# Performance work log

Measured on AMD Instinct MI355X. Metric: run time of the kernel, lower is better.

The kernel has to match this reference:

```python
"""Interleaved hybrid backbone for a flow-matching generator over latent tokens.

Layer i uses token mixer (i mod 2): 0 -> multi-scale pooling mixer (PoolFormer style),
1 -> multi-head latent attention (DeepSeek-V3 style, low-rank q/kv, decoupled 2-D axial
rotary key). Every layer is followed by a dense SwiGLU FFN. Every sub-layer uses sandwich
RMSNorm with adaLN shift/scale/gate from SiLU(c) (latent) or SiLU(c_ctx) (context).
Context tokens are an un-noised prefix through the same weights: they read only context,
while latent tokens read context + latent.

Inputs:  x (BATCH, SEQ, D_MODEL), c (BATCH, D_MODEL), ctx (BATCH, CTX_LEN, D_MODEL),
         c_ctx (D_MODEL,), plus per-layer parameters.
Output:  latent stream (BATCH, SEQ, D_MODEL).
"""
import jax, jax.numpy as jnp
from jax import lax

D_MODEL = 2048
BATCH = 2
SEQ = 8192
DEPTH = 4

GRID_W = 64
CTX_LEN = 256
N_MIXERS = 2
N_POOL_LAYERS = (DEPTH + 1) // 2
N_MLA_LAYERS = DEPTH // 2
POOL_WINDOWS = (2, 4, 8, 16)
POOL_GROUPS = len(POOL_WINDOWS)
POOL_GW = D_MODEL // POOL_GROUPS
N_HEADS = 16
Q_LORA = 512
KV_LORA = 512
QK_NOPE = 128
ROPE_DIM = 64
AXIS_DIM = ROPE_DIM // 2
V_DIM = 128
QK_DIM = QK_NOPE + ROPE_DIM
ATTN_SCALE = QK_DIM ** -0.5
ROPE_BASE = 10000.0
Q_BLOCK = 128
D_FF = ((8 * D_MODEL // 3 + 255) // 256) * 256
RMS_EPS = 1e-6
N_MOD = 6


def rmsnorm(x, g):
    xf = x.astype(jnp.float32)
    xf = xf * lax.rsqrt(jnp.mean(xf * xf, axis=-1, keepdims=True) + RMS_EPS)
    return (xf * g.astype(jnp.float32)).astype(x.dtype)


def modulate(h, shift, scale):
    return h * (1.0 + scale) + shift


def swiglu(u, w1, w3, w2):
    return (jax.nn.silu(u @ w1) * (u @ w3)) @ w2


def axial_rope_tables(L):
    """cos/sin of shape (L, 2, AXIS_DIM//2): axis 0 = row angles, axis 1 = column angles."""
    rows = L // GRID_W
    row = jnp.repeat(jnp.arange(rows, dtype=jnp.float32), GRID_W)
    col = jnp.tile(jnp.arange(GRID_W, dtype=jnp.float32), rows)
    inv = ROPE_BASE ** (-jnp.arange(0, AXIS_DIM, 2, dtype=jnp.float32) / AXIS_DIM)
    ang = jnp.stack([row[:, None] * inv, col[:, None] * inv], axis=1)
    return jnp.cos(ang), jnp.sin(ang)


def apply_axial_rope(x, cos, sin):
    """x: (B, L, [H,] ROPE_DIM); first half of dims rotated by row, second by column."""
    extra = x.ndim - 3
    half = AXIS_DIM // 2
    xs = x.reshape(x.shape[:-1] + (2, 2, half))
    bshape = (cos.shape[0],) + (1,) * extra + (2, half)
    c = cos.reshape(bshape).astype(x.dtype)
    s = sin.reshape(bshape).astype(x.dtype)
    x1, x2 = xs[..., 0, :], xs[..., 1, :]
    out = jnp.stack([x1 * c - x2 * s, x2 * c + x1 * s], axis=-2)
    return out.reshape(x.shape)


def pool_mixer(u, w, scale):
    """Multi-scale centred mean pooling minus identity, per-group linear map, channel scale.
    u: (B, L, D); w: (G, GW, GW); scale: (D,)."""
    B, L, D = u.shape
    t = jnp.arange(L)
    uf = u.astype(jnp.float32)
    csum = jnp.concatenate([jnp.zeros((B, 1, D), jnp.float32), lax.cumsum(uf, axis=1)], axis=1)
    outs = []
    for g, win in enumerate(POOL_WINDOWS):
        lo = jnp.clip(t - win // 2, 0, L)
        hi = jnp.clip(t + win // 2, 0, L)
        cs_g = csum[..., g * POOL_GW:(g + 1) * POOL_GW]
        cnt = (hi - lo).astype(jnp.float32)[None, :, None]
        outs.append((cs_g[:, hi] - cs_g[:, lo]) / cnt - uf[..., g * POOL_GW:(g + 1) * POOL_GW])
    pooled = jnp.stack(outs, axis=2).astype(u.dtype)
    y = jnp.einsum('blgc,gcd->blgd', pooled, w).reshape(B, L, D)
    return y * scale


def mla_queries(u, w_dq, q_norm, w_uq):
    B, L, _ = u.shape
    q = (rmsnorm(u @ w_dq, q_norm) @ w_uq).reshape(B, L, N_HEADS, QK_DIM)
    return q[..., :QK_NOPE], q[..., QK_NOPE:]


def mla_keys_values(u, w_dkv, kv_norm, w_ukv):
    B, L, _ = u.shape
    ckv = u @ w_dkv
    c_kv, k_rope = ckv[..., :KV_LORA], ckv[..., KV_LORA:]
    kv = (rmsnorm(c_kv, kv_norm) @ w_ukv).reshape(B, L, N_HEADS, QK_NOPE + V_DIM)
    return kv[..., :QK_NOPE], k_rope, kv[..., QK_NOPE:]


def attend(q_nope, q_rope, k_nope, k_rope, v):
    """q_*: (B, Q, H, .); k_nope, v: (B, K, H, .); k_rope shared over heads: (B, K, ROPE_DIM)."""
    s = jnp.einsum('bqhd,bkhd->bhqk', q_nope, k_nope) + jnp.einsum('bqhr,bkr->bhqk', q_rope, k_rope)
    p = jax.nn.softmax(s.astype(jnp.float32) * ATTN_SCALE, axis=-1).astype(v.dtype)
    return jnp.einsum('bhqk,bkhd->bqhd', p, v)


def blocked_attention(q_nope, q_rope, k_nope, k_rope, v):
    """Dense bidirectional attention swept over 128-query blocks."""
    B, L = q_nope.shape[:2]
    nb = L // Q_BLOCK

    def blocks(a):
        return jnp.moveaxis(a.reshape((B, nb, Q_BLOCK) + a.shape[2:]), 1, 0)

    out = lax.map(lambda qs: attend(qs[0], qs[1], k_nope, k_rope, v), (blocks(q_nope), blocks(q_rope)))
    return jnp.moveaxis(out, 0, 1).reshape(B, L, N_HEADS * V_DIM)


def mla_mixer(u, uc, cos, sin, w_dqkv, q_norm, w_uq, kv_norm, w_ukv, w_o, ctx_out):
    w_dq, w_dkv = w_dqkv[:, :Q_LORA], w_dqkv[:, Q_LORA:]
    qn, qr = mla_queries(u, w_dq, q_norm, w_uq)
    kn, kr, v = mla_keys_values(u, w_dkv, kv_norm, w_ukv)
    qr = apply_axial_rope(qr, cos, sin)
    kr = apply_axial_rope(kr, cos, sin)
    kn_c, kr_c, v_c = mla_keys_values(uc, w_dkv, kv_norm, w_ukv)
    k_nope = jnp.concatenate([kn_c, kn], axis=1)
    k_rope = jnp.concatenate([kr_c, kr], axis=1)
    vv = jnp.concatenate([v_c, v], axis=1)
    y = blocked_attention(qn, qr, k_nope, k_rope, vv) @ w_o
    yc = None
    if ctx_out:
        B, C = uc.shape[:2]
        qn_c, qr_c = mla_queries(uc, w_dq, q_norm, w_uq)
        yc = attend(qn_c, qr_c, kn_c, kr_c, v_c).reshape(B, C, N_HEADS * V_DIM) @ w_o
    return y, yc


def setup_inputs(seed: int = 0) -> dict:
    key = jax.random.key(seed)
    ks = jax.random.split(key, 18)
    D = D_MODEL

    def nrm(k, shape, scale):
        return jax.random.normal(k, shape, jnp.float32) * scale

    return {
        "x": nrm(ks[0], (BATCH, SEQ, D), 1.0),
        "c": nrm(ks[1], (BATCH, D), 1.0),
        "ctx": nrm(ks[2], (BATCH, CTX_LEN, D), 1.0),
        "c_ctx": nrm(ks[3], (D,), 1.0),
        "ada_w": nrm(ks[4], (DEPTH, D, N_MOD * D), 0.5 * D ** -0.5),
        "ada_b": nrm(ks[5], (DEPTH, N_MOD * D), 0.01),
        "norm_g": 1.0 + nrm(ks[6], (DEPTH, 4, D), 0.05),
        "pool_w": nrm(ks[7], (N_POOL_LAYERS, POOL_GROUPS, POOL_GW, POOL_GW), POOL_GW ** -0.5),
        "pool_scale": 1.0 + nrm(ks[8], (N_POOL_LAYERS, D), 0.1),
        "mla_w_dqkv": nrm(ks[9], (N_MLA_LAYERS, D, Q_LORA + KV_LORA + ROPE_DIM), D ** -0.5),
        "mla_q_norm": 1.0 + nrm(ks[10], (N_MLA_LAYERS, Q_LORA), 0.05),
        "mla_w_uq": nrm(ks[11], (N_MLA_LAYERS, Q_LORA, N_HEADS * QK_DIM), Q_LORA ** -0.5),
        "mla_kv_norm": 1.0 + nrm(ks[12], (N_MLA_LAYERS, KV_LORA), 0.05),
        "mla_w_ukv": nrm(ks[13], (N_MLA_LAYERS, KV_LORA, N_HEADS * (QK_NOPE + V_DIM)), KV_LORA ** -0.5),
        "mla_w_o": nrm(ks[14], (N_MLA_LAYERS, N_HEADS * V_DIM, D), (N_HEADS * V_DIM) ** -0.5),
        "ffn_w1": nrm(ks[15], (DEPTH, D, D_FF), D ** -0.5),
        "ffn_w3": nrm(ks[16], (DEPTH, D, D_FF), D ** -0.5),
        "ffn_w2": nrm(ks[17], (DEPTH, D_FF, D), D_FF ** -0.5),
    }


def reference(x, c, ctx, c_ctx, ada_w, ada_b, norm_g, pool_w, pool_scale, mla_w_dqkv, mla_q_norm,
              mla_w_uq, mla_kv_norm, mla_w_ukv, mla_w_o, ffn_w1, ffn_w3, ffn_w2):
    L = x.shape[1]
    cos, sin = axial_rope_tables(L)
    s_lat = jax.nn.silu(c)[:, None, :]
    s_ctx = jax.nn.silu(c_ctx)[None, None, :]
    h, hc = x, ctx
    for i in range(DEPTH):
        ctx_out = i < DEPTH - 1
        use_pool = i % N_MIXERS == 0
        j = i // N_MIXERS
        mod = jnp.split(s_lat @ ada_w[i] + ada_b[i], N_MOD, axis=-1)
        mod_c = jnp.split(s_ctx @ ada_w[i] + ada_b[i], N_MOD, axis=-1)
        u = modulate(rmsnorm(h, norm_g[i, 0]), mod[0], mod[1])
        if use_pool:
            y = pool_mixer(u, pool_w[j], pool_scale[j])
            if ctx_out:
                uc = modulate(rmsnorm(hc, norm_g[i, 0]), mod_c[0], mod_c[1])
                yc = pool_mixer(uc, pool_w[j], pool_scale[j])
        else:
            uc = modulate(rmsnorm(hc, norm_g[i, 0]), mod_c[0], mod_c[1])
            y, yc = mla_mixer(u, uc, cos, sin, mla_w_dqkv[j], mla_q_norm[j], mla_w_uq[j],
                              mla_kv_norm[j], mla_w_ukv[j], mla_w_o[j], ctx_out)
        h = h + mod[2] * rmsnorm(y, norm_g[i, 1])
        u = modulate(rmsnorm(h, norm_g[i, 2]), mod[3], mod[4])
        h = h + mod[5] * rmsnorm(swiglu(u, ffn_w1[i], ffn_w3[i], ffn_w2[i]), norm_g[i, 3])
        if ctx_out:
            hc = hc + mod_c[2] * rmsnorm(yc, norm_g[i, 1])
            uc = modulate(rmsnorm(hc, norm_g[i, 2]), mod_c[3], mod_c[4])
            hc = hc + mod_c[5] * rmsnorm(swiglu(uc, ffn_w1[i], ffn_w3[i], ffn_w2[i]), norm_g[i, 3])
    return h
```

## Files before the change

kernel.hip:

```cpp
#include <hip/hip_runtime.h>
#include <cstdio>
#include <cstdint>

#ifndef MK_PER_PHASE
#define MK_PER_PHASE 0
#endif

#ifndef PROBE_DBL
#define PROBE_DBL 0
#endif
#define LAS __attribute__((address_space(3)))
#define GAS __attribute__((address_space(1)))
typedef unsigned short bf16_t;
typedef short bf16x8 __attribute__((ext_vector_type(8)));
typedef short s16x4 __attribute__((ext_vector_type(4)));
typedef float f32x4 __attribute__((ext_vector_type(4)));
typedef float f32x2 __attribute__((ext_vector_type(2)));
typedef float f32x16 __attribute__((ext_vector_type(16)));
typedef unsigned u32x4 __attribute__((ext_vector_type(4)));
typedef unsigned u32x2 __attribute__((ext_vector_type(2)));

constexpr int D = 2048, SEQ = 8192, NB = 2, CTXL = 256, TL = NB * SEQ, TC = NB * CTXL, T = TL + TC;
constexpr int DFF = 5632, NH = 16, QKD = 192, NOPE = 128, ROPED = 64, VD = 128, QL = 512, KVL = 512;
constexpr int NDQKV = 1280;
// ... 74 lines not shown
#pragma unroll
        for (int b = 0; b < 2; ++b)
#pragma unroll
            for (int m = 0; m < 4; ++m)
#pragma unroll
                for (int n = 0; n < 2; ++n) acc[a][b][m][n] = (f32x4){0.f, 0.f, 0.f, 0.f};
    bf16x8 At[4][2], B0[2][2], B1[2][2];
    const char* cA = (const char*)g.A + (size_t)cur.pm * tstepA + (size_t)E.a_off(cur.pn) * 2 + (size_t)cur.kt0 * kstep; const char* cB = (const char*)g.Bt + (size_t)cur.pn * tstepB + (size_t)cur.kt0 * kstep;
    PG8_STAGE(PG8_SB(0, 0), cB, voffB); PG8_STAGE(PG8_SB(0, 1), cB + hstepB, voffB); PG8_STAGE(PG8_SA(0, 0), cA, voffA); PG8_STAGE(PG8_SA(0, 1), cA + hstepA, voffA);
    if (wr == 1) PG8_BAR;
    PG8_WAIT_V(2); PG8_BAR;
    PG8_STAGE(PG8_SB(1, 0), cB + kstep, voffB); PG8_STAGE(PG8_SA(1, 0), cA + kstep, voffA); PG8_STAGE(PG8_SB(1, 1), cB + hstepB + kstep, voffB);
    PG8_WAIT_V(6); PG8_BAR;
    for (;;) {
        const bool has_next = S.next(ui + 1, nxt);
        const char* nA = has_next ? (const char*)g.A + (size_t)nxt.pm * tstepA + (size_t)E.a_off(nxt.pn) * 2 + (size_t)nxt.kt0 * kstep : cA; const char* nB = has_next ? (const char*)g.Bt + (size_t)nxt.pn * tstepB + (size_t)nxt.kt0 * kstep : cB;
        const int nt = cur.nkt;
        for (int t = 0; t < nt; t += 2) {
            const bool last = (t == nt - 2);
            const char* a1 = cA + (size_t)(t + 1) * kstep;
            const char* a2 = last ? nA : cA + (size_t)(t + 2) * kstep; const char* b2 = last ? nB : cB + (size_t)(t + 2) * kstep;
            const char* a3 = a2 + kstep; const char* b3 = b2 + kstep;
            PG8_LDB(B0, 0, 0); PG8_LDB(B1, 0, 1); PG8_SCHED; PG8_LDA(At, 0, 0); PG8_STAGE(PG8_SA(1, 1), a1 + hstepA, voffA);
            PG8_WAIT_V(8); PG8_WAIT_L(0); PG8_BAR; PG8_MMA(0, 0, At, B0); PG8_MMA(0, 1, At, B1); PG8_BAR; PG8_SCHED;
            PG8_LDA(At, 0, 1); PG8_STAGE(PG8_SB(0, 0), b2, voffB); PG8_STAGE(PG8_SB(0, 1), b2 + hstepB, voffB); PG8_STAGE(PG8_SA(0, 0), a2, voffA);
            PG8_WAIT_V(8); PG8_WAIT_L(0); PG8_BAR; PG8_MMA(1, 0, At, B0); PG8_MMA(1, 1, At, B1); PG8_BAR; PG8_SCHED;
            PG8_LDB(B0, 1, 0); PG8_LDB(B1, 1, 1); PG8_SCHED; PG8_LDA(At, 1, 0); PG8_STAGE(PG8_SA(0, 1), a2 + hstepA, voffA);
            PG8_WAIT_V(8); PG8_WAIT_L(0); PG8_BAR; PG8_MMA(0, 0, At, B0); PG8_MMA(0, 1, At, B1); PG8_BAR; PG8_SCHED;
            PG8_LDA(At, 1, 1); PG8_STAGE(PG8_SB(1, 0), b3, voffB); PG8_STAGE(PG8_SB(1, 1), b3 + hstepB, voffB); PG8_STAGE(PG8_SA(1, 0), a3, voffA);
            PG8_WAIT_V(8); PG8_WAIT_L(0); PG8_BAR; PG8_MMA(1, 0, At, B0); PG8_MMA(1, 1, At, B1); PG8_BAR; PG8_SCHED;
        }
        if constexpr (ALIGN_EPI) { if (wr == 0) PG8_BAR; }
        E(acc, cur, wr, wc, fr, fq);
        if (!has_next) break;
#pragma unroll
        for (int a = 0; a < 2; ++a)
#pragma unroll
            for (int b = 0; b < 2; ++b)
#pragma unroll
                for (int m = 0; m < 4; ++m)
#pragma unroll
                    for (int n = 0; n < 2; ++n) acc[a][b][m][n] = (f32x4){0.f, 0.f, 0.f, 0.f};
        cur = nxt; cA = nA; cB = nB; ++ui;
        if constexpr (ALIGN_EPI) { if (wr == 1) PG8_BAR; }
    }
    PG8_WAIT_V(0);
    if constexpr (!ALIGN_EPI) { if (wr == 0) PG8_BAR; }
    PG8_BAR;
#undef PG8_SA
#undef PG8_SB
#undef PG8_STAGE
#undef PG8_LDA
#undef PG8_LDB
#undef PG8_MMA
#undef PG8_WAIT_V
#undef PG8_WAIT_L
#undef PG8_BAR
#undef PG8_SCHED
}

struct EpiStore {
    bf16_t* O; int ldc; float* ssq0; float* ssq1; int split0, split1; int a_grp_tiles, a_grp_off;
    __device__ __forceinline__ int a_off(int pn) const { return a_grp_tiles ? (pn / a_grp_tiles) * a_grp_off : 0; }
    __device__ __forceinline__ void operator()(const f32x4 (&acc)[2][2][4][2], const Unit& u, int wr, int wc, int fr, int fq) const {
        const int row0 = u.pm * BM + wr * 64 + fr, col0 = u.pn * BM + wc * 32 + 8 * fq;
        float* ssq = u.pn < split0 ? ssq0 : (u.pn < split1 ? ssq1 : nullptr);
#pragma unroll
        for (int ai = 0; ai < 2; ++ai)
#pragma unroll
            for (int m = 0; m < 4; ++m) { const int row = row0 + ai * HALF + m * 16; bf16_t* rowp = O + (size_t)row * ldc + col0; float s = 0.f;
#pragma unroll
                for (int bj = 0; bj < 2; ++bj) { const f32x4 v0 = acc[ai][bj][m][0], v1 = acc[ai][bj][m][1];
                    s += (v0[0] * v0[0] + v0[1] * v0[1]) + (v0[2] * v0[2] + v0[3] * v0[3]) + (v1[0] * v1[0] + v1[1] * v1[1]) + (v1[2] * v1[2] + v1[3] * v1[3]);
                    u32x4 w; w.x = cvt_pk_bf16(v0[0], v0[1]); w.y = cvt_pk_bf16(v0[2], v0[3]); w.z = cvt_pk_bf16(v1[0], v1[1]); w.w = cvt_pk_bf16(v1[2], v1[3]);
                    *(u32x4*)(rowp + bj * HALF) = w; }
                if (ssq) { s += __shfl_xor(s, 16); s += __shfl_xor(s, 32); if (fq == 0) ssq[(size_t)row * 8 + (u.pn & 1) * 4 + wc] = s; } }
    }
};
struct EpiY {
    bf16_t* O; float* Yp; int ldc, row_split, nsplit_rows; int a_grp_tiles, a_grp_off;
    __device__ __forceinline__ int a_off(int pn) const { return a_grp_tiles ? (pn / a_grp_tiles) * a_grp_off : 0; }
    __device__ __forceinline__ void operator()(const f32x4 (&acc)[2][2][4][2], const Unit& u, int wr, int wc, int fr, int fq) const {
        const int row0 = u.pm * BM + wr * 64 + fr, col0 = u.pn * BM + wc * 32 + 8 * fq;
        if (u.part < 0) {
#pragma unroll
            for (int ai = 0; ai < 2; ++ai)
#pragma unroll
                for (int m = 0; m < 4; ++m) { bf16_t* rowp = O + (size_t)(row0 + ai * HALF + m * 16) * ldc + col0;
#pragma unroll
                    for (int bj = 0; bj < 2; ++bj) { const f32x4 v0 = acc[ai][bj][m][0], v1 = acc[ai][bj][m][1];
                        u32x4 w; w.x = cvt_pk_bf16(v0[0], v0[1]); w.y = cvt_pk_bf16(v0[2], v0[3]); w.z = cvt_pk_bf16(v1[0], v1[1]); w.w = cvt_pk_bf16(v1[2], v1[3]);
                        *(u32x4*)(rowp + bj * HALF) = w; } }
        } else { float* slab = Yp + (size_t)u.part * nsplit_rows * ldc;
#pragma unroll
            for (int ai = 0; ai < 2; ++ai)
#pragma unroll
                for (int m = 0; m < 4; ++m) { float* rowp = slab + (size_t)(row0 + ai * HALF + m * 16 - row_split) * ldc + col0;
#pragma unroll
                    for (int bj = 0; bj < 2; ++bj) { *(f32x4*)(rowp + bj * HALF) = acc[ai][bj][m][0]; *(f32x4*)(rowp + bj * HALF + 4) = acc[ai][bj][m][1]; } }
        }
    }
};
struct EpiSwiGLU {
    bf16_t* O; int ldc;
    __device__ __forceinline__ int a_off(int) const { return 0; }
    __device__ __forceinline__ void operator()(const f32x4 (&acc)[2][2][4][2], const Unit& u, int wr, int wc, int fr, int fq) const {
        const int row0 = u.pm * BM + wr * 64 + fr, col0 = u.pn * HALF + wc * 32 + 8 * fq;
#pragma unroll
        for (int ai = 0; ai < 2; ++ai)
#pragma unroll
            for (int m = 0; m < 4; ++m) { const int row = row0 + ai * HALF + m * 16; float gv[8];
#pragma unroll
                for (int n = 0; n < 2; ++n)
#pragma unroll
                    for (int j = 0; j < 4; ++j) { const float a = acc[ai][0][m][n][j], b = acc[ai][1][m][n][j]; gv[n * 4 + j] = a * __builtin_amdgcn_rcpf(1.f + __expf(-a)) * b; }
                u32x4 w; w.x = cvt_pk_bf16(gv[0], gv[1]); w.y = cvt_pk_bf16(gv[2], gv[3]); w.z = cvt_pk_bf16(gv[4], gv[5]); w.w = cvt_pk_bf16(gv[6], gv[7]);
                *(u32x4*)(O + (size_t)row * ldc + col0) = w; }
    }
};
struct EpiUp {
    bf16_t* Q; bf16_t* KV; const float* ssq_q; const float* ssq_kv;
    __device__ __forceinline__ int a_off(int pn) const { return pn < NQ / BM ? 0 : QL; }
    __device__ __forceinline__ void operator()(const f32x4 (&acc)[2][2][4][2], const Unit& u, int wr, int wc, int fr, int fq) const {
        const bool isq = u.pn < NQ / BM; const int ldc = isq ? NQ : NKV; bf16_t* O = isq ? Q : KV; const float* ssq = isq ? ssq_q : ssq_kv;
        const int row0 = u.pm * BM + wr * 64 + fr, col0 = (isq ? u.pn : u.pn - NQ / BM) * BM + wc * 32 + 8 * fq;
        float rs[2][4];
#pragma unroll
        for (int ai = 0; ai < 2; ++ai)
#pragma unroll
            for (int m = 0; m < 4; ++m) { const int row = row0 + ai * HALF + m * 16;
                const f32x4 sa = *(const f32x4*)(ssq + (size_t)row * 8), sb = *(const f32x4*)(ssq + (size_t)row * 8 + 4);
                rs[ai][m] = __builtin_amdgcn_rsqf((((sa[0] + sa[1]) + (sa[2] + sa[3])) + ((sb[0] + sb[1]) + (sb[2] + sb[3]))) * (1.f / 512.f) + RMS_EPS); }
#pragma unroll
        for (int ai = 0; ai < 2; ++ai)
#pragma unroll
            for (int m = 0; m < 4; ++m) { const int row = row0 + ai * HALF + m * 16; bf16_t* rowp = O + (size_t)row * ldc + col0;
#pragma unroll
                for (int bj = 0; bj < 2; ++bj) { const f32x4 v0 = acc[ai][bj][m][0] * rs[ai][m], v1 = acc[ai][bj][m][1] * rs[ai][m];
                    u32x4 w; w.x = cvt_pk_bf16(v0[0], v0[1]); w.y = cvt_pk_bf16(v0[2], v0[3]); w.z = cvt_pk_bf16(v1[0], v1[1]); w.w = cvt_pk_bf16(v1[2], v1[3]);
                    *(u32x4*)(rowp + bj * HALF) = w; } }
    }
};
}
namespace att {
constexpr int QBLK = 32, KVBLK = 64;
constexpr float SCALE = 0.07216878364870322f;
constexpr float THR = 8.f;
#ifndef ATT_SDEPTH
#define ATT_SDEPTH 1
#endif
constexpr int SDEPTH = ATT_SDEPTH;
constexpr int SHM_V = KVBLK * VD * 2, SHM_K = KVBLK * QKD * 2;
constexpr int LDS_BYTES = 2 * SHM_V + 2 * SHM_K + NWAVES * 64 * 4;
#define KOFF(row, ch) ((row) * 384 + ((((ch) ^ (((row) >> 1) & 7))) << 4))
#define SBAR() __builtin_amdgcn_sched_barrier(0)
__device__ __forceinline__ int crow(int r, int hi) { return (r & 3) + 8 * (r >> 2) + 4 * hi; }

__device__ __forceinline__ void partialSM(f32x16& p0, f32x16& p1, float& m_reg, float& mn, float& alpha) {
    constexpr float C = SCALE * 1.4426950408889634f;
    float pmax = p0[0];
#pragma unroll
    for (int r = 1; r < 16; ++r) pmax = fmaxf(pmax, p0[r]);
#pragma unroll
    for (int r = 0; r < 16; ++r) pmax = fmaxf(pmax, p1[r]);
    { auto rr = __builtin_amdgcn_permlane32_swap(__float_as_uint(pmax), __float_as_uint(pmax), false, false);
      pmax = fmaxf(__uint_as_float(rr[0]), __uint_as_float(rr[1])); }
    if (__builtin_expect(__all(pmax - m_reg <= THR / SCALE), 1)) { mn = m_reg; alpha = 1.f; }
    else { mn = fmaxf(m_reg, pmax); alpha = __builtin_amdgcn_exp2f((m_reg - mn) * C); m_reg = mn; }
    const float mnC = -mn * C;
#pragma unroll
    for (int r = 0; r < 16; ++r) p0[r] = fmaf(p0[r], C, mnC);
#pragma unroll
    for (int r = 0; r < 16; ++r) p1[r] = fmaf(p1[r], C, mnC);
// ... 613 lines not shown
        if (r < N_UQ) { const int j = r / I_UQ, item = r % I_UQ, nblk = NQ / 32, kb = item / nblk, nb = item % nblk;
            tr_item(I.w_uq + (size_t)j * QL * NQ, NQ, kb * 64, nb * 32, WUP + (size_t)j * NUP * 512, 512, nb * 32, I.q_norm + j * QL, nullptr, scr, lane, att::SCALE * 1.4426950408889634f); continue; }
        r -= N_UQ;
        if (r < N_UKV) { const int j = r / I_UKV, item = r % I_UKV, nblk = NKV / 32, kb = item / nblk, nb = item % nblk;
            tr_item(I.w_ukv + (size_t)j * KVL * NKV, NKV, kb * 64, nb * 32, WUP + (size_t)j * NUP * 512, 512, NQ + nb * 32, I.kv_norm + j * KVL, nullptr, scr, lane); continue; }
        r -= N_UKV;
        { const int j = r / I_O, item = r % I_O, nblk = D / 32, kb = item / nblk, nb = item % nblk;
            tr_item(I.w_o + (size_t)j * D * D, D, kb * 64, nb * 32, WO + (size_t)j * D * D, D, nb * 32, nullptr, nullptr, scr, lane); }
    }
    { constexpr int PER = (NDQKV - 1088) * D / 8;
        for (int i = gtid; i < 2 * PER; i += ngt) { const int j = i / PER, q = i % PER; *(u32x4*)(WDQKV + (size_t)j * NDQKV * D + (size_t)1088 * D + (size_t)q * 8) = (u32x4){0u, 0u, 0u, 0u}; } }
    if (gtid < 128 * 16) { const int pos = gtid >> 4, f = gtid & 15; const float inv = powf(10000.f, -(float)(2 * f) / 32.f), ang = (float)pos * inv;
        float* tab = (float*)(ws + WS_ROPE); tab[gtid * 2] = cosf(ang); tab[gtid * 2 + 1] = sinf(ang); }
    { float* MODP = (float*)(ws + WS_G); constexpr int NSTRIP = NMOD / 256, KLEN = D / KSPL;
        for (int task = gw; task < 4 * NSTRIP * KSPL; task += ngw) { const int ks = task % KSPL, st = (task / KSPL) % NSTRIP, l = task / (KSPL * NSTRIP), k0 = ks * KLEN;
            float sv[3][2];
#pragma unroll
            for (int h = 0; h < 2; ++h) { const int k = k0 + h * 64 + lane; const float c0 = I.c[k], c1 = I.c[D + k], c2 = I.c_ctx[k];
                sv[0][h] = c0 / (1.f + __expf(-c0)); sv[1][h] = c1 / (1.f + __expf(-c1)); sv[2][h] = c2 / (1.f + __expf(-c2)); }
            const float* wp = I.ada_w + ((size_t)l * D + k0) * NMOD + st * 256 + lane * 4;
            f32x4 a0 = {0.f, 0.f, 0.f, 0.f}, a1 = a0, a2 = a0;
#pragma unroll
            for (int h = 0; h < 2; ++h)
#pragma unroll 8
                for (int kk = 0; kk < 64; ++kk) { const f32x4 w = __builtin_nontemporal_load((const f32x4*)(wp + (size_t)(h * 64 + kk) * NMOD));
                    a0 += w * __shfl(sv[0][h], kk); a1 += w * __shfl(sv[1][h], kk); a2 += w * __shfl(sv[2][h], kk); }
            float* mp = MODP + (size_t)ks * 12 * NMOD + (size_t)l * 3 * NMOD + st * 256 + lane * 4;
            *(f32x4*)mp = a0; *(f32x4*)(mp + NMOD) = a1; *(f32x4*)(mp + 2 * NMOD) = a2;
        } }
}

struct RN { const float* xin_lat; const float* xin_ctx; const bf16_t* hin; const bf16_t* Y; const float* Yp; int nparts; const float* gate; const float* gY; bf16_t* hout; float* fout;
            const float* gN; const float* shift; const float* scale; bf16_t* U; int nrows; const float* modp; const float* bias; float* mod_out; };
template <bool HAS_Y, bool WRITE_U, bool HIN_F32, bool HOUT_F32, bool MODP_IN = false>
__device__ __forceinline__ void resid_norm(const RN& a, LAS unsigned char* lds, int gw, int ngw, int tid) {
    asm volatile("" : "+v"(tid)); const int lane = tid & 63;
    typedef const GAS char* gcp; typedef GAS char* gp;
    if (MODP_IN) {
        for (int i = (gw * 64 + lane); i < 12 * NMOD / 4; i += ngw * 64) { f32x4 acc = *(const GAS f32x4*)((gcp)a.bias + 16 * ((size_t)(i / (3 * NMOD / 4)) * (NMOD / 4) + i % (NMOD / 4)));
            for (int p = 0; p < KSPL; ++p) acc += *(const GAS f32x4*)((gcp)a.modp + ((size_t)p * 12 * NMOD + (size_t)i * 4) * 4);
            *(GAS f32x4*)((gp)a.mod_out + (size_t)i * 16) = acc; } }
    for (int i = tid; i < 3 * (D / 4); i += NTHREADS) { const int s = i / (D / 4), c4 = i % (D / 4); LAS f32x4* t = (LAS f32x4*)(lds + s * 24576) + c4;
        if (HAS_Y) t[0] = *(const GAS f32x4*)((gcp)(a.gate + (size_t)s * NMOD) + 16 * c4) * *(const GAS f32x4*)((gcp)a.gY + 16 * c4);
        if (WRITE_U) { f32x4 sc, sh;
            if (MODP_IN) { sh = *(const GAS f32x4*)((gcp)a.bias + 16 * c4); sc = *(const GAS f32x4*)((gcp)a.bias + 16 * (D / 4 + c4));
                for (int p = 0; p < KSPL; ++p) { const float* mp = a.modp + (size_t)p * 12 * NMOD + (size_t)s * NMOD; sh += *(const GAS f32x4*)((gcp)mp + 16 * c4); sc += *(const GAS f32x4*)((gcp)mp + 16 * (D / 4 + c4)); } }
            else { sc = *(const GAS f32x4*)((gcp)(a.scale + (size_t)s * NMOD) + 16 * c4); sh = *(const GAS f32x4*)((gcp)(a.shift + (size_t)s * NMOD) + 16 * c4); }
            t[D / 4] = *(const GAS f32x4*)((gcp)a.gN + 16 * c4) * (sc + 1.f); t[2 * (D / 4)] = sh; } }
    __syncthreads();
    const unsigned l16 = (unsigned)lane * 16u, l8 = (unsigned)lane * 8u;
    const int nrows = a.nrows, nparts = a.nparts;
#define LDF4(base, j) (*(const GAS f32x4*)((gcp)(base) + l16 + 1024u * (j)))
#define LDB4(base, j) (*(const GAS u32x2*)((gcp)(base) + l8 + 512u * (j)))
#define UNPK(w) ((f32x4){bf_lo((w).x), bf_hi((w).x), bf_lo((w).y), bf_hi((w).y)})
#define RN_LOAD(hf, hw, yw, r) do { \
        if (HIN_F32) { const float* hp_ = (r) < TL ? a.xin_lat + (size_t)(r) * D : a.xin_ctx + (size_t)((r) - TL) * D; _Pragma("unroll") for (int j = 0; j < 8; ++j) hf[j] = LDF4(hp_, j); } \
        else { const bf16_t* hp_ = a.hin + (size_t)(r) * D; _Pragma("unroll") for (int j = 0; j < 8; ++j) hw[j] = LDB4(hp_, j); } \
        if (HAS_Y && !((r) >= TL && nparts > 0)) { const bf16_t* yr_ = a.Y + (size_t)(r) * D; _Pragma("unroll") for (int j = 0; j < 8; ++j) yw[j] = LDB4(yr_, j); } } while (0)
#define RN_PROC(hf, hw, yw, r) do { const int s_ = (r) < SEQ ? 0 : ((r) < TL ? 1 : 2); const LAS f32x4* tb_ = (const LAS f32x4*)(lds + s_ * 24576) + lane; f32x4 h[8]; \
        _Pragma("unroll") for (int j = 0; j < 8; ++j) h[j] = HIN_F32 ? hf[j] : UNPK(hw[j]); \
        if (HAS_Y) { f32x4 y[8]; float sy = 0.f; \
            if ((r) >= TL && nparts > 0) { _Pragma("unroll") for (int j = 0; j < 8; ++j) y[j] = (f32x4){0.f, 0.f, 0.f, 0.f}; \
                for (int p = 0; p < nparts; ++p) { const float* yp_ = a.Yp + ((size_t)p * TC + ((r) - TL)) * D; _Pragma("unroll") for (int j = 0; j < 8; ++j) y[j] += LDF4(yp_, j); } } \
            else { _Pragma("unroll") for (int j = 0; j < 8; ++j) y[j] = UNPK(yw[j]); } \
            _Pragma("unroll") for (int j = 0; j < 8; ++j) sy += (y[j][0] * y[j][0] + y[j][1] * y[j][1]) + (y[j][2] * y[j][2] + y[j][3] * y[j][3]); \
            const float rs_ = __builtin_amdgcn_rsqf(wave_sum(sy) * (1.f / D) + RMS_EPS); \
            _Pragma("unroll") for (int j = 0; j < 8; ++j) h[j] += tb_[64 * j] * (y[j] * rs_); } \
        if (HOUT_F32) { float* op_ = a.fout + (size_t)(r) * D; _Pragma("unroll") for (int j = 0; j < 8; ++j) *(GAS f32x4*)((gp)op_ + l16 + 1024u * j) = h[j]; } \
        else if (a.hout) { bf16_t* op_ = a.hout + (size_t)(r) * D; _Pragma("unroll") for (int j = 0; j < 8; ++j) { u32x2 w; w.x = cvt_pk_bf16(h[j][0], h[j][1]); w.y = cvt_pk_bf16(h[j][2], h[j][3]); *(GAS u32x2*)((gp)op_ + l8 + 512u * j) = w; } } \
        if (WRITE_U) { float ss = 0.f; \
            _Pragma("unroll") for (int j = 0; j < 8; ++j) ss += (h[j][0] * h[j][0] + h[j][1] * h[j][1]) + (h[j][2] * h[j][2] + h[j][3] * h[j][3]); \
            const float rstd_ = __builtin_amdgcn_rsqf(wave_sum(ss) * (1.f / D) + RMS_EPS); bf16_t* ur_ = a.U + (size_t)(r) * D; \
            _Pragma("unroll") for (int j = 0; j < 8; ++j) { const f32x4 u = (h[j] * rstd_) * tb_[D / 4 + 64 * j] + tb_[2 * (D / 4) + 64 * j]; u32x2 w; w.x = cvt_pk_bf16(u[0], u[1]); w.y = cvt_pk_bf16(u[2], u[3]); \
                *(GAS u32x2*)((gp)ur_ + l8 + 512u * j) = w; } } } while (0)
    f32x4 hfA[8], hfB[8]; u32x2 hwA[8], hwB[8], ywA[8], ywB[8];
    int r = gw;
    if (r < nrows) RN_LOAD(hfA, hwA, ywA, r);
    while (r < nrows) {
        int rn = r + ngw;
        if (rn < nrows) RN_LOAD(hfB, hwB, ywB, rn);
        RN_PROC(hfA, hwA, ywA, r);
        r = rn; if (r >= nrows) break;
        rn = r + ngw;
        if (rn < nrows) RN_LOAD(hfA, hwA, ywA, rn);
        RN_PROC(hfB, hwB, ywB, r);
        r = rn;
    }
#undef LDF4
#undef LDB4
#undef UNPK
#undef RN_LOAD
#undef RN_PROC
    __syncthreads();
}

// ... 73 lines not shown
#if MK_PER_PHASE
    const int lo = args.ph_lo, hi = args.ph_hi;
#else
    constexpr int lo = 0, hi = N_PHASES;
#endif
    const bool use_bar = (hi - lo) > 1;
    XcdBarrier bar; bar.bar = (unsigned*)(ws + WS_CTL) + CW_BAR; bar.x = 0; bar.st = MISC + 8;
    if (use_bar) bar = xcd_barrier_post((unsigned*)(ws + WS_CTL) + CW_BAR, MISC + 8);
#define IN(k) (lo <= (k) && (k) < hi)
#if PROBE_DBL == 9
#define PHASE_END(k) do { if (hi > (k) + 1) { xcd_barrier(bar); xcd_barrier(bar); } } while (0)
#else
#define PHASE_END(k) do { if (hi > (k) + 1) xcd_barrier(bar); } while (0)
#endif
#define SITE() int tid = threadIdx.x, G = G0, bid = bid0; asm volatile("" : "+v"(tid), "+s"(G), "+s"(bid)); const int lane = tid & 63, wave = __builtin_amdgcn_readfirstlane(tid >> 6), gw = bid * NWAVES + wave, gtid = bid * NTHREADS + tid, ngw = G * NWAVES, ngt = G * NTHREADS; \
               (void)lane; (void)gw; (void)gtid; (void)ngw; (void)ngt; const __attribute__((address_space(4))) char* kp_ = (const __attribute__((address_space(4))) char*)__builtin_amdgcn_kernarg_segment_ptr(); asm volatile("" : "+s"(kp_)); \
               unsigned char* wsl = *(unsigned char* const __attribute__((address_space(4)))*)(kp_ + 19 * 8); asm volatile("" : "+s"(wsl))
#define KIN(k) (*(const float* const __attribute__((address_space(4)))*)(kp_ + (k) * 8))
#define KOUT() (*(float* const __attribute__((address_space(4)))*)(kp_ + 18 * 8))
#define WP(type, off) ((type*)(wsl + (off)))

    if (EN_P0 && IN(0)) { SITE();
        In I; I.x = KIN(0); I.c = KIN(1); I.ctx = KIN(2); I.c_ctx = KIN(3); I.ada_w = KIN(4); I.ada_b = KIN(5); I.norm_g = KIN(6); I.pool_w = KIN(7);
        I.pool_scale = KIN(8); I.w_dqkv = KIN(9); I.q_norm = KIN(10); I.w_uq = KIN(11); I.kv_norm = KIN(12); I.w_ukv = KIN(13); I.w_o = KIN(14); I.w1 = KIN(15); I.w3 = KIN(16); I.w2 = KIN(17);
        prologue(I, wsl, lds, gw, ngw, wave, lane, gtid, ngt); PHASE_END(0); }
    if (EN_P1 && IN(1)) { SITE();
        RN a; a.xin_lat = KIN(0); a.xin_ctx = KIN(2); a.hin = nullptr; a.Y = nullptr; a.Yp = nullptr; a.nparts = 0; a.gate = nullptr; a.gY = nullptr; a.hout = nullptr; a.fout = nullptr;
        a.gN = KIN(6); a.shift = nullptr; a.scale = nullptr; a.U = WP(bf16_t, WS_U); a.nrows = T; a.modp = WP(const float, WS_G); a.bias = KIN(5); a.mod_out = WP(float, WS_MOD);
        resid_norm<false, true, true, false, true>(a, lds, gw, ngw, tid); PHASE_END(1); }

    for (int L = 0; L < 4; ++L) {
        const int base = 2 + 8 * L, j = L >> 1; const bool pool = (L & 1) == 0;
        const int Mrows = (L == 3) ? TL : T;
        if (EN_S0 && IN(base + 0)) { SITE();
            if (pool) { pool_phase(WP(const bf16_t, WS_U), WP(bf16_t, WS_P), bid, G, tid);
#if PROBE_DBL == 2
                pool_phase(WP(const bf16_t, WS_U), WP(bf16_t, WS_P), bid, G, tid);
#endif
            }
            else { float* SSQ = WP(float, WS_SSQ);
                pg8::Gemm g{WP(const bf16_t, WS_U), WP(const bf16_t, WS_WDQKV) + (size_t)j * NDQKV * D, T, NDQKV, D, D, D}; pg8::StaticOrder S; S.init(T, NDQKV, D, G, bid);
                pg8::EpiStore E{WP(bf16_t, WS_CQKV), NDQKV, SSQ, SSQ + (size_t)8 * T, 2, 4, 0, 0};
                pg8::gemm_phase<pg8::EpiStore, pg8::StaticOrder>(lds, g, S, E);
                }
            PHASE_END(base + 0); }
        if (EN_S1 && !pool && IN(base + 1)) { SITE(); float* SSQ = WP(float, WS_SSQ);
            krope_phase(WP(const bf16_t, WS_CQKV), WP(bf16_t, WS_KR), WP(const float, WS_ROPE), gtid, ngt);
            pg8::Gemm g{WP(const bf16_t, WS_CQKV), WP(const bf16_t, WS_WUP) + (size_t)j * NUP * 512, T, NUP, 512, NDQKV, 512}; pg8::StaticOrder S; S.init(T, NUP, 512, G, bid);
            pg8::EpiUp E{WP(bf16_t, WS_Q), WP(bf16_t, WS_KV), SSQ, SSQ + (size_t)8 * T};
            pg8::gemm_phase<pg8::EpiUp, pg8::StaticOrder>(lds, g, S, E);
#if PROBE_DBL == 3
            __syncthreads(); pg8::gemm_phase<pg8::EpiUp, pg8::StaticOrder>(lds, g, S, E);
#endif
            PHASE_END(base + 1); }
        if (EN_S2 && !pool && IN(base + 2)) { SITE();
            const bf16_t* Qb = WP(const bf16_t, WS_Q); const bf16_t* KV = WP(const bf16_t, WS_KV); bf16_t* P = WP(bf16_t, WS_P);
            const int nlat = NB * NH * (SEQ / 256), nunits = nlat + (L == 1 ? NB * NH : 0);
            for (int u = bid; u < nunits; u += G) {
                att::Unit A;
                if (u < nlat) { const int pair = (u >> 8) * 8 + (u & 7), qb = (u & 255) >> 3, b = pair >> 4, h = pair & 15; const int row0 = b * SEQ + qb * 256;
                    A.Qb = Qb + (size_t)row0 * NQ + h * QKD; A.KVh = KV + h * 256; A.Ob = P + (size_t)row0 * D + h * VD; A.kb_lat = b * SEQ; A.nt_lat = SEQ / 64; A.kb_ctx = TL + b * CTXL; A.NT = SEQ / 64 + CTXL / 64; A.qpos0 = qb * 256; }
                else { const int v = u - nlat, b = v >> 4, h = v & 15; const int row0 = TL + b * CTXL;
                    A.Qb = Qb + (size_t)row0 * NQ + h * QKD; A.KVh = KV + h * 256; A.Ob = P + (size_t)row0 * D + h * VD; A.kb_lat = 0; A.nt_lat = 0; A.kb_ctx = row0; A.NT = CTXL / 64; A.qpos0 = -1; }
                att::attn_unit5(A, WP(const bf16_t, WS_KR), WP(const float, WS_ROPE), lds);
            }
            PHASE_END(base + 2); }
        if (EN_S3 && IN(base + 3)) { SITE();
            pg8::Gemm g; pg8::EpiY E{WP(bf16_t, WS_Y), WP(float, WS_YP), D, TL, TC, 0, 0}; pg8::HybridOrder S;
            if (pool) { g = pg8::Gemm{WP(const bf16_t, WS_P), WP(const bf16_t, WS_WPOOL) + (size_t)j * D * 512, Mrows, D, 512, D, 512}; E.a_grp_tiles = 2; E.a_grp_off = 512; S.init(TL, Mrows, D, 512, G, bid, SPLIT_POOL); }
            else { g = pg8::Gemm{WP(const bf16_t, WS_P), WP(const bf16_t, WS_WO) + (size_t)j * D * D, Mrows, D, D, D, D}; S.init(TL, Mrows, D, D, G, bid, SPLIT_WO); }
            pg8::gemm_phase<pg8::EpiY, pg8::HybridOrder>(lds, g, S, E);
#if PROBE_DBL == 7
            __syncthreads(); pg8::gemm_phase<pg8::EpiY, pg8::HybridOrder>(lds, g, S, E);
#endif
            PHASE_END(base + 3); }
        if (EN_S4 && IN(base + 4)) { SITE(); const float* modL = WP(const float, WS_MOD) + (size_t)L * 3 * NMOD; const float* gL = KIN(6) + (size_t)L * 4 * D;
            RN a; a.xin_lat = KIN(0); a.xin_ctx = KIN(2); a.hin = WP(const bf16_t, WS_H); a.Y = WP(const bf16_t, WS_Y); a.Yp = WP(const float, WS_YP); a.nparts = Mrows > TL ? (pool ? SPLIT_POOL : SPLIT_WO) : 0; a.gate = modL + 2 * D; a.gY = gL + D;
            a.hout = WP(bf16_t, WS_H); a.fout = nullptr; a.gN = gL + 2 * D; a.shift = modL + 3 * D; a.scale = modL + 4 * D; a.U = WP(bf16_t, WS_U); a.nrows = Mrows; a.modp = nullptr; a.bias = nullptr; a.mod_out = nullptr;
            if (L == 0) resid_norm<true, true, true, false>(a, lds, gw, ngw, tid); else resid_norm<true, true, false, false>(a, lds, gw, ngw, tid);
            PHASE_END(base + 4); }
        if (EN_S5 && IN(base + 5)) { SITE(); pg8::Gemm g{WP(const bf16_t, WS_U), WP(const bf16_t, WS_W13) + (size_t)L * 2 * DFF * D, Mrows, 2 * DFF, D, D, D}; pg8::StaticOrder S; S.init(Mrows, 2 * DFF, D, G, bid);
            pg8::EpiSwiGLU E{WP(bf16_t, WS_G), DFF};
            pg8::gemm_phase<pg8::EpiSwiGLU, pg8::StaticOrder>(lds, g, S, E);
            PHASE_END(base + 5); }
        if (EN_S6 && IN(base + 6)) { SITE();
            pg8::Gemm g{WP(const bf16_t, WS_G), WP(const bf16_t, WS_W2) + (size_t)L * D * DFF, Mrows, D, DFF, DFF, DFF}; pg8::HybridOrder S; S.init(TL, Mrows, D, DFF, G, bid, SPLIT_FFN2);
            pg8::EpiY E{WP(bf16_t, WS_Y), WP(float, WS_YP), D, TL, TC, 0, 0};
            pg8::gemm_phase<pg8::EpiY, pg8::HybridOrder>(lds, g, S, E);
#if PROBE_DBL == 6
            __syncthreads(); pg8::gemm_phase<pg8::EpiY, pg8::HybridOrder>(lds, g, S, E);
#endif
            PHASE_END(base + 6); }
        if (EN_S7 && IN(base + 7)) { SITE(); const float* modL = WP(const float, WS_MOD) + (size_t)L * 3 * NMOD; const float* gL = KIN(6) + (size_t)L * 4 * D;
            RN a; a.xin_lat = nullptr; a.xin_ctx = nullptr; a.hin = WP(const bf16_t, WS_H); a.Y = WP(const bf16_t, WS_Y); a.Yp = WP(const float, WS_YP); a.nparts = L < 3 ? SPLIT_FFN2 : 0; a.gate = modL + 5 * D; a.gY = gL + 3 * D; a.modp = nullptr; a.bias = nullptr; a.mod_out = nullptr;
            if (L < 3) { a.hout = WP(bf16_t, WS_H); a.fout = nullptr; a.gN = gL + 4 * D; a.shift = modL + 3 * NMOD; a.scale = modL + 3 * NMOD + D; a.U = WP(bf16_t, WS_U); a.nrows = T;
                resid_norm<true, true, false, false>(a, lds, gw, ngw, tid); }
            else { a.hout = nullptr; a.fout = KOUT(); a.gN = nullptr; a.shift = nullptr; a.scale = nullptr; a.U = nullptr; a.nrows = TL;
                resid_norm<true, false, false, true>(a, lds, gw, ngw, tid); }
            PHASE_END(base + 7); }
    }
#undef IN
#undef PHASE_END
}

extern "C" void kernel_launch(void* const* d_in, const int* in_sizes, int n_in, void* d_out, int out_size, void* d_ws, size_t ws_size, hipStream_t stream) {
    static int grid = 0;
    if (grid == 0) {
        if (n_in != 18 || in_sizes[0] != TL * D || out_size != TL * D || ws_size < WS_END) { fprintf(stderr, "kernel_launch: unexpected shapes (n_in %d, in0 %d, out %d, ws %zu); nothing launched\n", n_in, n_in > 0 ? in_sizes[0] : -1, out_size, ws_size); grid = -1; return; }
        int dev = 0, cus = 0, per_cu = 0;
        if (hipGetDevice(&dev) != hipSuccess || hipDeviceGetAttribute(&cus, hipDeviceAttributeMultiprocessorCount, dev) != hipSuccess) { grid = -1; return; }
        if (hipFuncSetAttribute((const void*)mk_fwd, hipFuncAttributeMaxDynamicSharedMemorySize, LDS_BYTES) != hipSuccess) { fprintf(stderr, "kernel_launch: hipFuncSetAttribute failed\n"); grid = -1; return; }
        if (hipOccupancyMaxActiveBlocksPerMultiprocessor(&per_cu, (const void*)mk_fwd, NTHREADS, LDS_BYTES) != hipSuccess || per_cu < 1) { fprintf(stderr, "kernel_launch: occupancy query says %d blocks per CU\n", per_cu); }
        (void)hipGetLastError();
        grid = cus;
    }
    if (grid < 0) return;
    if (hipMemsetAsync((char*)d_ws + WS_CTL, 0, CTL_ZERO_BYTES, stream) != hipSuccess) return;
    Args a{};
    for (int i = 0; i < 18; ++i) a.in[i] = (const float*)d_in[i];
    a.out = (float*)d_out; a.ws = (unsigned char*)d_ws;
#if MK_PER_PHASE
    for (int p = 0; p < N_PHASES; ++p) { const int k = p - 2, L = k >> 3, s = k & 7; if (p >= 2 && (L & 1) == 0 && (s == 1 || s == 2)) continue;
        a.ph_lo = p; a.ph_hi = p + 1; hipLaunchKernelGGL(mk_fwd, dim3(grid), dim3(NTHREADS), LDS_BYTES, stream, a); }
#else
    a.ph_lo = 0; a.ph_hi = N_PHASES; hipLaunchKernelGGL(mk_fwd, dim3(grid), dim3(NTHREADS), LDS_BYTES, stream, a);
#endif
    const hipError_t le = hipPeekAtLastError();
    if (le != hipSuccess) fprintf(stderr, "kernel_launch: launch failed: %s\n", hipGetErrorName(le));
}
```

Measured before the change: 8.260 ms.

## Reorder pool mixer as projection-then-pool, fusing pooling into residual norm

Removes the separate pooling phase for pool layers. The grouped pool projection now runs directly on the modulated input U, and the multi-window average-minus-identity pooling is applied afterwards inside resid_norm when it reads Y. This relies on pooling being linear and per-channel so it commutes with the projection. It drops one grid-wide phase and barrier plus the P buffer round trip, and the projection no longer uses split-K partials for context rows. In exchange resid_norm does many more strided row reads for the pooling windows. An optional sc1 store variant for epilogues is added, off by default.

After: 8.159 ms. Within noise of the previous version (-1.2%).

```diff
diff --git a/kernel.hip b/kernel.hip
--- a/kernel.hip
+++ b/kernel.hip
@@ -130,6 +130,9 @@
         }
         if constexpr (ALIGN_EPI) { if (wr == 0) PG8_BAR; }
         E(acc, cur, wr, wc, fr, fq);
+#if PROBE_DBL == 11
+        asm volatile("" ::: "memory"); E(acc, cur, wr, wc, fr, fq);
+#endif
         if (!has_next) break;
 #pragma unroll
         for (int a = 0; a < 2; ++a)
@@ -157,6 +160,16 @@
 #undef PG8_SCHED
 }
 
+#ifndef EPI_SC1
+#define EPI_SC1 0
+#endif
+__device__ __forceinline__ void st16(void* p, u32x4 w) {
+#if EPI_SC1
+    asm volatile("global_store_dwordx4 %0, %1, off sc1\n\ts_nop 1" :: "v"(p), "v"(w) : "memory");
+#else
+    *(u32x4*)p = w;
+#endif
+}
 struct EpiStore {
     bf16_t* O; int ldc; float* ssq0; float* ssq1; int split0, split1; int a_grp_tiles, a_grp_off;
     __device__ __forceinline__ int a_off(int pn) const { return a_grp_tiles ? (pn / a_grp_tiles) * a_grp_off : 0; }
@@ -171,7 +184,7 @@
                 for (int bj = 0; bj < 2; ++bj) { const f32x4 v0 = acc[ai][bj][m][0], v1 = acc[ai][bj][m][1];
                     s += (v0[0] * v0[0] + v0[1] * v0[1]) + (v0[2] * v0[2] + v0[3] * v0[3]) + (v1[0] * v1[0] + v1[1] * v1[1]) + (v1[2] * v1[2] + v1[3] * v1[3]);
                     u32x4 w; w.x = cvt_pk_bf16(v0[0], v0[1]); w.y = cvt_pk_bf16(v0[2], v0[3]); w.z = cvt_pk_bf16(v1[0], v1[1]); w.w = cvt_pk_bf16(v1[2], v1[3]);
-                    *(u32x4*)(rowp + bj * HALF) = w; }
+                    st16(rowp + bj * HALF, w); }
                 if (ssq) { s += __shfl_xor(s, 16); s += __shfl_xor(s, 32); if (fq == 0) ssq[(size_t)row * 8 + (u.pn & 1) * 4 + wc] = s; } }
     }
 };
@@ -188,7 +201,7 @@
 #pragma unroll
                     for (int bj = 0; bj < 2; ++bj) { const f32x4 v0 = acc[ai][bj][m][0], v1 = acc[ai][bj][m][1];
                         u32x4 w; w.x = cvt_pk_bf16(v0[0], v0[1]); w.y = cvt_pk_bf16(v0[2], v0[3]); w.z = cvt_pk_bf16(v1[0], v1[1]); w.w = cvt_pk_bf16(v1[2], v1[3]);
-                        *(u32x4*)(rowp + bj * HALF) = w; } }
+                        st16(rowp + bj * HALF, w); } }
         } else { float* slab = Yp + (size_t)u.part * nsplit_rows * ldc;
 #pragma unroll
             for (int ai = 0; ai < 2; ++ai)
@@ -213,7 +226,7 @@
 #pragma unroll
                     for (int j = 0; j < 4; ++j) { const float a = acc[ai][0][m][n][j], b = acc[ai][1][m][n][j]; gv[n * 4 + j] = a * __builtin_amdgcn_rcpf(1.f + __expf(-a)) * b; }
                 u32x4 w; w.x = cvt_pk_bf16(gv[0], gv[1]); w.y = cvt_pk_bf16(gv[2], gv[3]); w.z = cvt_pk_bf16(gv[4], gv[5]); w.w = cvt_pk_bf16(gv[6], gv[7]);
-                *(u32x4*)(O + (size_t)row * ldc + col0) = w; }
+                st16(O + (size_t)row * ldc + col0, w); }
     }
 };
 struct EpiUp {
@@ -236,7 +249,7 @@
 #pragma unroll
                 for (int bj = 0; bj < 2; ++bj) { const f32x4 v0 = acc[ai][bj][m][0] * rs[ai][m], v1 = acc[ai][bj][m][1] * rs[ai][m];
                     u32x4 w; w.x = cvt_pk_bf16(v0[0], v0[1]); w.y = cvt_pk_bf16(v0[2], v0[3]); w.z = cvt_pk_bf16(v1[0], v1[1]); w.w = cvt_pk_bf16(v1[2], v1[3]);
-                    *(u32x4*)(rowp + bj * HALF) = w; } }
+                    st16(rowp + bj * HALF, w); } }
     }
 };
 }
@@ -916,7 +929,7 @@
 
 struct RN { const float* xin_lat; const float* xin_ctx; const bf16_t* hin; const bf16_t* Y; const float* Yp; int nparts; const float* gate; const float* gY; bf16_t* hout; float* fout;
             const float* gN; const float* shift; const float* scale; bf16_t* U; int nrows; const float* modp; const float* bias; float* mod_out; };
-template <bool HAS_Y, bool WRITE_U, bool HIN_F32, bool HOUT_F32, bool MODP_IN = false>
+template <bool HAS_Y, bool WRITE_U, bool HIN_F32, bool HOUT_F32, bool MODP_IN = false, bool POOLY = false>
 __device__ __forceinline__ void resid_norm(const RN& a, LAS unsigned char* lds, int gw, int ngw, int tid) {
     asm volatile("" : "+v"(tid)); const int lane = tid & 63;
     typedef const GAS char* gcp; typedef GAS char* gp;
@@ -940,11 +953,18 @@
 #define RN_LOAD(hf, hw, yw, r) do { \
         if (HIN_F32) { const float* hp_ = (r) < TL ? a.xin_lat + (size_t)(r) * D : a.xin_ctx + (size_t)((r) - TL) * D; _Pragma("unroll") for (int j = 0; j < 8; ++j) hf[j] = LDF4(hp_, j); } \
         else { const bf16_t* hp_ = a.hin + (size_t)(r) * D; _Pragma("unroll") for (int j = 0; j < 8; ++j) hw[j] = LDB4(hp_, j); } \
-        if (HAS_Y && !((r) >= TL && nparts > 0)) { const bf16_t* yr_ = a.Y + (size_t)(r) * D; _Pragma("unroll") for (int j = 0; j < 8; ++j) yw[j] = LDB4(yr_, j); } } while (0)
+        if (HAS_Y && !POOLY && !((r) >= TL && nparts > 0)) { const bf16_t* yr_ = a.Y + (size_t)(r) * D; _Pragma("unroll") for (int j = 0; j < 8; ++j) yw[j] = LDB4(yr_, j); } } while (0)
 #define RN_PROC(hf, hw, yw, r) do { const int s_ = (r) < SEQ ? 0 : ((r) < TL ? 1 : 2); const LAS f32x4* tb_ = (const LAS f32x4*)(lds + s_ * 24576) + lane; f32x4 h[8]; \
         _Pragma("unroll") for (int j = 0; j < 8; ++j) h[j] = HIN_F32 ? hf[j] : UNPK(hw[j]); \
         if (HAS_Y) { f32x4 y[8]; float sy = 0.f; \
-            if ((r) >= TL && nparts > 0) { _Pragma("unroll") for (int j = 0; j < 8; ++j) y[j] = (f32x4){0.f, 0.f, 0.f, 0.f}; \
+            if (POOLY) {   \
+                int sb_, L_; if ((r) < TL) { sb_ = ((r) / SEQ) * SEQ; L_ = SEQ; } else { sb_ = TL + (((r) - TL) / CTXL) * CTXL; L_ = CTXL; } const int t_ = (r) - sb_; const bf16_t* zs_ = a.Y + (size_t)sb_ * D; \
+                _Pragma("unroll") for (int g = 0; g < 4; ++g) { const int w2_ = 1 << g, lo_ = max(t_ - w2_, 0), hi_ = min(t_ + w2_, L_); const float inv_ = 1.f / (float)(hi_ - lo_); \
+                    f32x4 s0_ = {0.f, 0.f, 0.f, 0.f}, s1_ = s0_; \
+                    _Pragma("unroll") for (int i = 0; i < 2 * w2_; ++i) { const int q_ = t_ - w2_ + i; const bool ok_ = q_ >= 0 && q_ < L_; const bf16_t* zr_ = zs_ + (size_t)(ok_ ? q_ : t_) * D; \
+                        const u32x2 wa_ = LDB4(zr_, 2 * g), wb_ = LDB4(zr_, 2 * g + 1); const float m_ = ok_ ? 1.f : 0.f; s0_ += UNPK(wa_) * m_; s1_ += UNPK(wb_) * m_; } \
+                    const bf16_t* zc_ = zs_ + (size_t)t_ * D; const u32x2 ca_ = LDB4(zc_, 2 * g), cb_ = LDB4(zc_, 2 * g + 1); y[2 * g] = s0_ * inv_ - UNPK(ca_); y[2 * g + 1] = s1_ * inv_ - UNPK(cb_); } } \
+            else if ((r) >= TL && nparts > 0) { _Pragma("unroll") for (int j = 0; j < 8; ++j) y[j] = (f32x4){0.f, 0.f, 0.f, 0.f}; \
                 for (int p = 0; p < nparts; ++p) { const float* yp_ = a.Yp + ((size_t)p * TC + ((r) - TL)) * D; _Pragma("unroll") for (int j = 0; j < 8; ++j) y[j] += LDF4(yp_, j); } } \
             else { _Pragma("unroll") for (int j = 0; j < 8; ++j) y[j] = UNPK(yw[j]); } \
             _Pragma("unroll") for (int j = 0; j < 8; ++j) sy += (y[j][0] * y[j][0] + y[j][1] * y[j][1]) + (y[j][2] * y[j][2] + y[j][3] * y[j][3]); \
@@ -1084,17 +1104,10 @@
     for (int L = 0; L < 4; ++L) {
         const int base = 2 + 8 * L, j = L >> 1; const bool pool = (L & 1) == 0;
         const int Mrows = (L == 3) ? TL : T;
-        if (EN_S0 && IN(base + 0)) { SITE();
-            if (pool) { pool_phase(WP(const bf16_t, WS_U), WP(bf16_t, WS_P), bid, G, tid);
-#if PROBE_DBL == 2
-                pool_phase(WP(const bf16_t, WS_U), WP(bf16_t, WS_P), bid, G, tid);
-#endif
-            }
-            else { float* SSQ = WP(float, WS_SSQ);
-                pg8::Gemm g{WP(const bf16_t, WS_U), WP(const bf16_t, WS_WDQKV) + (size_t)j * NDQKV * D, T, NDQKV, D, D, D}; pg8::StaticOrder S; S.init(T, NDQKV, D, G, bid);
-                pg8::EpiStore E{WP(bf16_t, WS_CQKV), NDQKV, SSQ, SSQ + (size_t)8 * T, 2, 4, 0, 0};
-                pg8::gemm_phase<pg8::EpiStore, pg8::StaticOrder>(lds, g, S, E);
-                }
+        if (EN_S0 && !pool && IN(base + 0)) { SITE(); float* SSQ = WP(float, WS_SSQ);
+            pg8::Gemm g{WP(const bf16_t, WS_U), WP(const bf16_t, WS_WDQKV) + (size_t)j * NDQKV * D, T, NDQKV, D, D, D}; pg8::StaticOrder S; S.init(T, NDQKV, D, G, bid);
+            pg8::EpiStore E{WP(bf16_t, WS_CQKV), NDQKV, SSQ, SSQ + (size_t)8 * T, 2, 4, 0, 0};
+            pg8::gemm_phase<pg8::EpiStore, pg8::StaticOrder>(lds, g, S, E);
             PHASE_END(base + 0); }
         if (EN_S1 && !pool && IN(base + 1)) { SITE(); float* SSQ = WP(float, WS_SSQ);
             krope_phase(WP(const bf16_t, WS_CQKV), WP(bf16_t, WS_KR), WP(const float, WS_ROPE), gtid, ngt);
@@ -1119,7 +1132,7 @@
             PHASE_END(base + 2); }
         if (EN_S3 && IN(base + 3)) { SITE();
             pg8::Gemm g; pg8::EpiY E{WP(bf16_t, WS_Y), WP(float, WS_YP), D, TL, TC, 0, 0}; pg8::HybridOrder S;
-            if (pool) { g = pg8::Gemm{WP(const bf16_t, WS_P), WP(const bf16_t, WS_WPOOL) + (size_t)j * D * 512, Mrows, D, 512, D, 512}; E.a_grp_tiles = 2; E.a_grp_off = 512; S.init(TL, Mrows, D, 512, G, bid, SPLIT_POOL); }
+            if (pool) { g = pg8::Gemm{WP(const bf16_t, WS_U), WP(const bf16_t, WS_WPOOL) + (size_t)j * D * 512, Mrows, D, 512, D, 512}; E.a_grp_tiles = 2; E.a_grp_off = 512; S.init(Mrows, Mrows, D, 512, G, bid, 1); }
             else { g = pg8::Gemm{WP(const bf16_t, WS_P), WP(const bf16_t, WS_WO) + (size_t)j * D * D, Mrows, D, D, D, D}; S.init(TL, Mrows, D, D, G, bid, SPLIT_WO); }
             pg8::gemm_phase<pg8::EpiY, pg8::HybridOrder>(lds, g, S, E);
 #if PROBE_DBL == 7
@@ -1127,9 +1140,9 @@
 #endif
             PHASE_END(base + 3); }
         if (EN_S4 && IN(base + 4)) { SITE(); const float* modL = WP(const float, WS_MOD) + (size_t)L * 3 * NMOD; const float* gL = KIN(6) + (size_t)L * 4 * D;
-            RN a; a.xin_lat = KIN(0); a.xin_ctx = KIN(2); a.hin = WP(const bf16_t, WS_H); a.Y = WP(const bf16_t, WS_Y); a.Yp = WP(const float, WS_YP); a.nparts = Mrows > TL ? (pool ? SPLIT_POOL : SPLIT_WO) : 0; a.gate = modL + 2 * D; a.gY = gL + D;
+            RN a; a.xin_lat = KIN(0); a.xin_ctx = KIN(2); a.hin = WP(const bf16_t, WS_H); a.Y = WP(const bf16_t, WS_Y); a.Yp = WP(const float, WS_YP); a.nparts = (!pool && Mrows > TL) ? SPLIT_WO : 0; a.gate = modL + 2 * D; a.gY = gL + D;
             a.hout = WP(bf16_t, WS_H); a.fout = nullptr; a.gN = gL + 2 * D; a.shift = modL + 3 * D; a.scale = modL + 4 * D; a.U = WP(bf16_t, WS_U); a.nrows = Mrows; a.modp = nullptr; a.bias = nullptr; a.mod_out = nullptr;
-            if (L == 0) resid_norm<true, true, true, false>(a, lds, gw, ngw, tid); else resid_norm<true, true, false, false>(a, lds, gw, ngw, tid);
+            if (L == 0) resid_norm<true, true, true, false, false, true>(a, lds, gw, ngw, tid); else if (pool) resid_norm<true, true, false, false, false, true>(a, lds, gw, ngw, tid); else resid_norm<true, true, false, false>(a, lds, gw, ngw, tid);
             PHASE_END(base + 4); }
         if (EN_S5 && IN(base + 5)) { SITE(); pg8::Gemm g{WP(const bf16_t, WS_U), WP(const bf16_t, WS_W13) + (size_t)L * 2 * DFF * D, Mrows, 2 * DFF, D, D, D}; pg8::StaticOrder S; S.init(Mrows, 2 * DFF, D, G, bid);
             pg8::EpiSwiGLU E{WP(bf16_t, WS_G), DFF};
@@ -1172,7 +1185,7 @@
     for (int i = 0; i < 18; ++i) a.in[i] = (const float*)d_in[i];
     a.out = (float*)d_out; a.ws = (unsigned char*)d_ws;
 #if MK_PER_PHASE
-    for (int p = 0; p < N_PHASES; ++p) { const int k = p - 2, L = k >> 3, s = k & 7; if (p >= 2 && (L & 1) == 0 && (s == 1 || s == 2)) continue;
+    for (int p = 0; p < N_PHASES; ++p) { const int k = p - 2, L = k >> 3, s = k & 7; if (p >= 2 && (L & 1) == 0 && s <= 2) continue;
         a.ph_lo = p; a.ph_hi = p + 1; hipLaunchKernelGGL(mk_fwd, dim3(grid), dim3(NTHREADS), LDS_BYTES, stream, a); }
 #else
     a.ph_lo = 0; a.ph_hi = N_PHASES; hipLaunchKernelGGL(mk_fwd, dim3(grid), dim3(NTHREADS), LDS_BYTES, stream, a);
```
